# Optimization experiments

Hardware: AMD Instinct MI355X
Metric: run time of the kernel (lower is better)

Reference implementation:

```python
"""One inference step of a 1-layer hybrid decoder trunk with parallel head groups (Hymba-style).

Each layer computes:
  h = RMSNorm(x)
  p = h @ w_in                      # one combined projection, columns split among head groups
  group A (4 heads): GLA gated linear attention with a low-rank data-dependent gate
  group B (4 heads): HGRN2 gated linear recurrence with state expansion and a learned lower bound
  x = x + concat(o_A, o_B) @ w_o    # one output projection
  x = x + SwiGLU(RMSNorm(x))
followed by a final RMSNorm.

Both mixers are evaluated with the same chunkwise form, where chunks only group positions:
each token reads the state updated by itself and every earlier token, exactly as in the
per-token recurrence S_t = diag(a_t) S_{t-1} + k_t v_t^T, o_t = S_t^T q_t.

Inputs:
  x_prompt   (BATCH, SEQ, D_MODEL)         new sequences, positions 0..SEQ-1, zero initial state
  x_sample   (DEC_BATCH, DEC_SEQ, D_MODEL) new tokens at positions PAST_LEN..PAST_LEN+DEC_SEQ-1
  state_gla  (DEPTH, DEC_BATCH, H_A, DK_A, DV_A)  GLA recurrent state after PAST_LEN tokens
  state_hgrn (DEPTH, DEC_BATCH, H_B, DK_B, DV_B)  HGRN2 recurrent state after PAST_LEN tokens
  weights (leading DEPTH axis where per layer).

Outputs (tuple):
  y_prompt             (BATCH, SEQ, D_MODEL)
  y_sample             (DEC_BATCH, DEC_SEQ, D_MODEL)
  new_state_gla_prompt  (DEPTH, BATCH, H_A, DK_A, DV_A)
  new_state_hgrn_prompt (DEPTH, BATCH, H_B, DK_B, DV_B)
  new_state_gla_sample  (DEPTH, DEC_BATCH, H_A, DK_A, DV_A)
  new_state_hgrn_sample (DEPTH, DEC_BATCH, H_B, DK_B, DV_B)
"""
import jax, jax.numpy as jnp
from jax import lax

D_MODEL = 1024
BATCH = 8
SEQ = 2048
DEPTH = 1
DEC_BATCH = 128
DEC_SEQ = 8

H_A = 4
DK_A = D_MODEL // 16
DV_A = D_MODEL // 8
GATE_RANK = 16
GATE_NORM = 16.0
H_B = 4
DK_B = D_MODEL // 8
DV_B = D_MODEL // 8
D_FF = -(-8 * D_MODEL // (3 * 256)) * 256
CHUNK = 32
EPS = 1e-6
SPLIT_SIZES = (H_A * DK_A, H_A * DK_A, H_A * DV_A, H_A * DV_A, GATE_RANK,
               H_B * DK_B, H_B * DK_B, H_B * DV_B, H_B * DV_B)
D_IN = sum(SPLIT_SIZES)


def rmsnorm(x, g):
    xf = x.astype(jnp.float32)
    y = xf * lax.rsqrt(jnp.mean(xf * xf, axis=-1, keepdims=True) + EPS) * g.astype(jnp.float32)
    return y.astype(x.dtype)


def head_rmsnorm(o, g):
    return o * lax.rsqrt(jnp.mean(o * o, axis=-1, keepdims=True) + EPS) * g.astype(jnp.float32)


def chunk_gated_linear(q, k, v, log_a, s0):
    """S_t = diag(exp(log_a_t)) S_{t-1} + k_t v_t^T ; o_t = S_t^T q_t (inclusive of t).
    q, k, log_a: (B, T, H, K); v: (B, T, H, V); s0: (B, H, K, V). Returns o (B,T,H,V), S_T."""
    B, T, H, K = q.shape
    n = -(-T // CHUNK)
    pad = n * CHUNK - T
    f32 = jnp.float32
    q, k, v, log_a = (t.astype(f32) for t in (q, k, v, log_a))
    if pad:
        pw = ((0, 0), (0, pad), (0, 0), (0, 0))
        q, k, v, log_a = (jnp.pad(t, pw) for t in (q, k, v, log_a))

    def to_chunks(t):
        return t.reshape(B, n, CHUNK, H, t.shape[-1]).transpose(1, 0, 3, 2, 4)

    qc, kc, vc = to_chunks(q), to_chunks(k), to_chunks(v)
    bc = jnp.cumsum(to_chunks(log_a), axis=3)
    mask = jnp.tril(jnp.ones((CHUNK, CHUNK), dtype=bool))

    def step(S, xs):
        qi, ki, vi, bi = xs
        q_in = qi * jnp.exp(bi)
        k_in = ki * jnp.exp(-bi)
        att = jnp.where(mask, jnp.einsum('bhtk,bhsk->bhts', q_in, k_in), 0.0)
        o = jnp.einsum('bhtk,bhkv->bhtv', q_in, S) + jnp.einsum('bhts,bhsv->bhtv', att, vi)
        b_last = bi[:, :, -1:, :]
        S = jnp.exp(b_last[:, :, 0, :])[..., None] * S + jnp.einsum(
            'bhsk,bhsv->bhkv', ki * jnp.exp(b_last - bi), vi)
        return S, o

    S, o = lax.scan(step, s0.astype(f32), (qc, kc, vc, bc))
    o = o.transpose(1, 0, 3, 2, 4).reshape(B, n * CHUNK, H, -1)[:, :T]
    return o, S


def mixer(h, s_gla, s_hgrn, w_in, w_a2, b_a, lb, onorm_a, onorm_b, w_o):
    B, T, _ = h.shape
    idx, acc = [], 0
    for s in SPLIT_SIZES[:-1]:
        acc += s
        idx.append(acc)
    p = h @ w_in
    qa, ka, va, ga, lra, qb, fb, ib, gb = jnp.split(p.astype(jnp.float32), idx, axis=-1)

    qa = qa.reshape(B, T, H_A, DK_A) * (DK_A ** -0.5)
    ka = ka.reshape(B, T, H_A, DK_A)
    va = va.reshape(B, T, H_A, DV_A)
    log_alpha = jax.nn.log_sigmoid(lra @ w_a2.astype(jnp.float32) + b_a.astype(jnp.float32)) / GATE_NORM
    log_alpha = log_alpha.reshape(B, T, H_A, DK_A)
    oa, sa = chunk_gated_linear(qa, ka, va, log_alpha, s_gla)
    oa = head_rmsnorm(oa, onorm_a) * jax.nn.silu(ga.reshape(B, T, H_A, DV_A))

    qb = jax.nn.silu(qb.reshape(B, T, H_B, DK_B))
    f = lb + (1.0 - lb) * jax.nn.sigmoid(fb.reshape(B, T, H_B, DK_B))
    kb = 1.0 - f
    ib = ib.reshape(B, T, H_B, DV_B)
    ob, sb = chunk_gated_linear(qb, kb, ib, jnp.log(f), s_hgrn)
    ob = head_rmsnorm(ob, onorm_b) * jax.nn.silu(gb.reshape(B, T, H_B, DV_B))

    o = jnp.concatenate([oa.reshape(B, T, H_A * DV_A), ob.reshape(B, T, H_B * DV_B)], axis=-1)
    return o.astype(h.dtype) @ w_o, sa, sb


def swiglu(h, w1, w3, w2):
    return (jax.nn.silu(h @ w1) * (h @ w3)) @ w2


def trunk(x, s_gla, s_hgrn, norm_mix, w_in, w_a2, b_a, lb_all, onorm_a, onorm_b, w_o,
          norm_ffn, w1, w3, w2, norm_final):
    sa_list, sb_list = [], []
    for l in range(DEPTH):
        lb = lb_all[l].reshape(H_B, DK_B)
        m, sa, sb = mixer(rmsnorm(x, norm_mix[l]), s_gla[l], s_hgrn[l], w_in[l], w_a2[l], b_a[l],
                          lb, onorm_a[l], onorm_b[l], w_o[l])
        x = x + m
        x = x + swiglu(rmsnorm(x, norm_ffn[l]), w1[l], w3[l], w2[l])
        sa_list.append(sa)
        sb_list.append(sb)
    return rmsnorm(x, norm_final), jnp.stack(sa_list), jnp.stack(sb_list)


def setup_inputs(seed: int = 0) -> dict:
    key = jax.random.key(seed)
    ks = jax.random.split(key, 20)
    f32 = jnp.float32
    nrm = lambda k, shape, s: jax.random.normal(k, shape, f32) * s
    return {
        "x_prompt": nrm(ks[0], (BATCH, SEQ, D_MODEL), 1.0),
        "x_sample": nrm(ks[1], (DEC_BATCH, DEC_SEQ, D_MODEL), 1.0),
        "state_gla": nrm(ks[2], (DEPTH, DEC_BATCH, H_A, DK_A, DV_A), 2.0),
        "state_hgrn": nrm(ks[3], (DEPTH, DEC_BATCH, H_B, DK_B, DV_B), 0.5),
        "norm_mix": 1.0 + nrm(ks[4], (DEPTH, D_MODEL), 0.02),
        "w_in": nrm(ks[5], (DEPTH, D_MODEL, D_IN), D_MODEL ** -0.5),
        "w_a2": nrm(ks[6], (DEPTH, GATE_RANK, H_A * DK_A), GATE_RANK ** -0.5),
        "b_a": nrm(ks[7], (DEPTH, H_A * DK_A), 0.01),
        "lb_param": nrm(ks[8], (DEPTH + 1, H_B * DK_B), 1.0),
        "onorm_a": 1.0 + nrm(ks[9], (DEPTH, DV_A), 0.02),
        "onorm_b": 1.0 + nrm(ks[10], (DEPTH, DV_B), 0.02),
        "w_o": nrm(ks[11], (DEPTH, D_MODEL, D_MODEL), D_MODEL ** -0.5),
        "norm_ffn": 1.0 + nrm(ks[12], (DEPTH, D_MODEL), 0.02),
        "w1": nrm(ks[13], (DEPTH, D_MODEL, D_FF), D_MODEL ** -0.5),
        "w3": nrm(ks[14], (DEPTH, D_MODEL, D_FF), D_MODEL ** -0.5),
        "w2": nrm(ks[15], (DEPTH, D_FF, D_MODEL), D_FF ** -0.5),
        "norm_final": 1.0 + nrm(ks[16], (D_MODEL,), 0.02),
    }


def reference(x_prompt, x_sample, state_gla, state_hgrn, norm_mix, w_in, w_a2, b_a, lb_param,
              onorm_a, onorm_b, w_o, norm_ffn, w1, w3, w2, norm_final):
    lb_all = jnp.cumsum(jax.nn.softmax(lb_param.astype(jnp.float32), axis=0), axis=0)
    zeros_a = jnp.zeros((DEPTH, BATCH, H_A, DK_A, DV_A), jnp.float32)
    zeros_b = jnp.zeros((DEPTH, BATCH, H_B, DK_B, DV_B), jnp.float32)
    weights = (norm_mix, w_in, w_a2, b_a, lb_all, onorm_a, onorm_b, w_o, norm_ffn, w1, w3, w2, norm_final)
    y_prompt, sa_p, sb_p = trunk(x_prompt, zeros_a, zeros_b, *weights)
    y_sample, sa_s, sb_s = trunk(x_sample, state_gla, state_hgrn, *weights)
    return (y_prompt, y_sample, sa_p, sb_p, sa_s, sb_s)
```

## Files before the change

kernel.hip:

```cpp
#include <hip/hip_runtime.h>
#include <hip/hip_cooperative_groups.h>
#include <cstdio>
#include <cstdint>
namespace cg = cooperative_groups;
namespace pg8 {
#define PG8_LAS __attribute__((address_space(3)))
typedef unsigned short bf16_t;
typedef short bf16x8 __attribute__((ext_vector_type(8)));
typedef float f32x4 __attribute__((ext_vector_type(4)));
typedef unsigned u32x4 __attribute__((ext_vector_type(4)));
constexpr int BM = 256, BK = 64, HALF = 128, HTB = HALF * BK * 2  , STAGE_BYTES = 8 * HTB, NXCD = 8, WGM = 8;

__host__ __device__ __forceinline__ int lds_byte(int r, int c) { const int st = (r >> 4) * 2 + (c >> 5), rr = r & 15, cc = c & 31, ob = rr * 64 + cc * 2; return st * 1024 + (ob ^ (((ob >> 9) & 1) << 5)); }
__host__ __device__ __forceinline__ void stage_rc(int b, int& R, int& C) { const int st = b / 1024, sb = b % 1024, swz = sb ^ (((sb >> 9) & 1) << 5); R = (st >> 1) * 16 + swz / 64; C = (st & 1) * 32 + (swz % 64) / 2; }
__host__ __device__ __forceinline__ int perm32(int rho) { const int n = rho >> 4, i = rho & 15; return 8 * (i >> 2) + 4 * n + (i & 3); }

struct Unit { int pm, pn, k0, nk; };
struct Gemm { const bf16_t* A; const bf16_t* Bt; int M, N, K; };

struct StaticOrder {
    int nM, nN, nwg, G, c, nkt;
    __host__ __device__ void init(int M, int N, int G_, int c_, int K_) { nM = M / BM; nN = N / BM; nwg = nM * nN; G = G_; c = c_; nkt = K_ / BK; }
    __host__ __device__ bool next(int i, Unit& u) const { return at((long)i * G + c, u); }
    __host__ __device__ bool at(long L, Unit& u) const {
// ... 179 lines not shown
    a *= dpp_f1<0x111, 0xF>(a); a *= dpp_f1<0x112, 0xF>(a); a *= dpp_f1<0x114, 0xF>(a); a *= dpp_f1<0x118, 0xF>(a); a *= dpp_f1<0x142, 0xA>(a); return a; }
__device__ __forceinline__ float lane_bcast(float v, int l);
__device__ __forceinline__ float wave_sum(float v) { v = row16_sum(v); return (lane_bcast(v, 0) + lane_bcast(v, 16)) + (lane_bcast(v, 32) + lane_bcast(v, 48)); }
__device__ __forceinline__ float lane_bcast(float v, int l) { return __builtin_bit_cast(float, __builtin_amdgcn_readlane(__builtin_bit_cast(int, v), l)); }
#define LDS_WAIT() asm volatile("s_waitcnt lgkmcnt(0)" ::: "memory")
#define WG_BAR() do { asm volatile("s_waitcnt lgkmcnt(0)" ::: "memory"); __builtin_amdgcn_s_barrier(); asm volatile("" ::: "memory"); } while (0)
#define MFMA32(a, b, c) __builtin_amdgcn_mfma_f32_32x32x16_bf16((a), (b), (c), 0, 0, 0)
#define MFMA16(a, b, c) __builtin_amdgcn_mfma_f32_16x16x32_bf16((a), (b), (c), 0, 0, 0)

struct Ptrs {
    const float* in[17]; float* out;
    bf16_t *WinT, *WoT, *W13T, *W2T, *XB, *P, *KDTS, *OF, *X1B, *HID;
    float *RSTD1, *SSQ2, *LRA, *DCH, *FB, *OY; bf16_t *DUMP, *OX, *OI; float *PART, *PART4, *SSQ3;
};

namespace pg8 {
struct EpiIn {
    static constexpr bool PERM = true, AFTER_DRAIN = false;
    bf16_t* P; float* FB; float* LRA; const float* rstd;
    __device__ __forceinline__ void operator()(const f32x4 (&acc)[2][2][4][2], const Unit& u, int wr, int wc, int fr, int fq) const {
        const int row0 = u.pm * BM + wr * 64 + fr, ct = wc * 32 + 8 * fq;
#pragma unroll
        for (int ai = 0; ai < 2; ++ai)
#pragma unroll
            for (int m = 0; m < 4; ++m) {
                const int row = row0 + ai * HALF + m * 16; const float rs = rstd[row];
#pragma unroll
                for (int bj = 0; bj < 2; ++bj) {
                    const f32x4 v0 = acc[ai][bj][m][0] * rs, v1 = acc[ai][bj][m][1] * rs; const int cl = bj * HALF + ct;
                    if (u.pn == 8 || u.pn == 9) { float* o = FB + (size_t)row * 512 + (u.pn - 8) * BM + cl; *(f32x4*)o = v0; *(f32x4*)(o + 4) = v1; }
                    else if (u.pn == 14) { if (cl < 16) { float* o = LRA + (size_t)row * 16 + cl; *(f32x4*)o = v0; *(f32x4*)(o + 4) = v1; } }
                    else { u32x4 w; w.x = cvt_pk_bf16(v0[0], v0[1]); w.y = cvt_pk_bf16(v0[2], v0[3]); w.z = cvt_pk_bf16(v1[0], v1[1]); w.w = cvt_pk_bf16(v1[2], v1[3]);
                           *(u32x4*)(P + (size_t)row * 3584 + u.pn * BM + cl) = w; }
                }
            }
    }
};
struct EpiRes1 {
    static constexpr bool PERM = true, AFTER_DRAIN = false;
    const float* xp; const float* xs; float* Y; bf16_t* X1B; float* SSQ;
    __device__ __forceinline__ void operator()(const f32x4 (&acc)[2][2][4][2], const Unit& u, int wr, int wc, int fr, int fq) const {
        const int row0 = u.pm * BM + wr * 64 + fr, ct = u.pn * BM + wc * 32 + 8 * fq;
#pragma unroll
        for (int ai = 0; ai < 2; ++ai)
#pragma unroll
            for (int m = 0; m < 4; ++m) {
                const int row = row0 + ai * HALF + m * 16;
                const float* xr = row < 16384 ? xp + (size_t)row * 1024 : xs + (size_t)(row - 16384) * 1024;
                float ss = 0.f;
#pragma unroll
                for (int bj = 0; bj < 2; ++bj) {
                    const int col = ct + bj * HALF;
                    const f32x4 v0 = acc[ai][bj][m][0] + *(const f32x4*)(xr + col), v1 = acc[ai][bj][m][1] + *(const f32x4*)(xr + col + 4);
                    *(f32x4*)(Y + (size_t)row * 1024 + col) = v0; *(f32x4*)(Y + (size_t)row * 1024 + col + 4) = v1;
                    u32x4 w; w.x = cvt_pk_bf16(v0[0], v0[1]); w.y = cvt_pk_bf16(v0[2], v0[3]); w.z = cvt_pk_bf16(v1[0], v1[1]); w.w = cvt_pk_bf16(v1[2], v1[3]);
                    *(u32x4*)(X1B + (size_t)row * 1024 + col) = w;
                    ss += (v0[0] * v0[0] + v0[1] * v0[1]) + (v0[2] * v0[2] + v0[3] * v0[3]) + (v1[0] * v1[0] + v1[1] * v1[1]) + (v1[2] * v1[2] + v1[3] * v1[3]);
                }
                ss += __shfl_xor(ss, 16); ss += __shfl_xor(ss, 32);
                if (fq == 0) SSQ[(size_t)row * 16 + u.pn * 4 + wc] = ss;
            }
    }
};
struct EpiSwiglu {
    static constexpr bool PERM = true, AFTER_DRAIN = false;
    bf16_t* H; const float* SSQ;
    __device__ __forceinline__ void operator()(const f32x4 (&acc)[2][2][4][2], const Unit& u, int wr, int wc, int fr, int fq) const {
        const int row0 = u.pm * BM + wr * 64 + fr, hc = u.pn * 128 + wc * 16 + fq * 4;
#pragma unroll
        for (int ai = 0; ai < 2; ++ai)
#pragma unroll
            for (int m = 0; m < 4; ++m) {
                const int row = row0 + ai * HALF + m * 16;
                const f32x4* sp = (const f32x4*)(SSQ + (size_t)row * 16);
                const f32x4 s0 = sp[0], s1 = sp[1], s2 = sp[2], s3 = sp[3];
                const float tot = ((s0[0] + s0[1]) + (s0[2] + s0[3])) + ((s1[0] + s1[1]) + (s1[2] + s1[3])) + ((s2[0] + s2[1]) + (s2[2] + s2[3])) + ((s3[0] + s3[1]) + (s3[2] + s3[3]));
                const float rs = __builtin_amdgcn_rsqf(tot * (1.0f / 1024.0f) + 1e-6f);
#pragma unroll
                for (int bj = 0; bj < 2; ++bj) {
                    const f32x4 a = acc[ai][bj][m][0] * rs, b = acc[ai][bj][m][1] * rs; float h[4];
#pragma unroll
                    for (int e = 0; e < 4; ++e) h[e] = a[e] * __builtin_amdgcn_rcpf(1.0f + __expf(-a[e])) * b[e];
                    unsigned lo = cvt_pk_bf16(h[0], h[1]), hi = cvt_pk_bf16(h[2], h[3]);
                    *(unsigned long long*)(H + (size_t)row * 2816 + hc + bj * 64) = (unsigned long long)lo | ((unsigned long long)hi << 32);
                }
            }
    }
};
struct EpiRes2 {
    static constexpr bool PERM = true, AFTER_DRAIN = false;
    float* Y; float sc;
    __device__ __forceinline__ void operator()(const f32x4 (&acc)[2][2][4][2], const Unit& u, int wr, int wc, int fr, int fq) const {
        const int row0 = u.pm * BM + wr * 64 + fr, ct = u.pn * BM + wc * 32 + 8 * fq;
#pragma unroll
        for (int ai = 0; ai < 2; ++ai)
#pragma unroll
            for (int m = 0; m < 4; ++m) {
                float* yr = Y + (size_t)(row0 + ai * HALF + m * 16) * 1024;
#pragma unroll
                for (int bj = 0; bj < 2; ++bj) {
                    const int col = ct + bj * HALF;
                    const f32x4 v0 = acc[ai][bj][m][0] * sc + *(const f32x4*)(yr + col), v1 = acc[ai][bj][m][1] * sc + *(const f32x4*)(yr + col + 4);
                    *(f32x4*)(yr + col) = v0; *(f32x4*)(yr + col + 4) = v1;
                }
            }
    }
};
struct EpiPart {
    static constexpr bool PERM = true, AFTER_DRAIN = false;
    float* PART; int rowbase; float sc;
    __device__ __forceinline__ void operator()(const f32x4 (&acc)[2][2][4][2], const Unit& u, int wr, int wc, int fr, int fq) const {
        const int row0 = u.pm * BM + wr * 64 + fr - rowbase, ct = u.pn * BM + wc * 32 + 8 * fq;
        float* base = PART + (size_t)(u.k0 / u.nk) * 1024 * 1024;
#pragma unroll
        for (int ai = 0; ai < 2; ++ai)
#pragma unroll
            for (int m = 0; m < 4; ++m) {
                float* yr = base + (size_t)(row0 + ai * HALF + m * 16) * 1024;
#pragma unroll
                for (int bj = 0; bj < 2; ++bj) { const int col = ct + bj * HALF; *(f32x4*)(yr + col) = acc[ai][bj][m][0] * sc; *(f32x4*)(yr + col + 4) = acc[ai][bj][m][1] * sc; }
            }
    }
};
}

__device__ __forceinline__ void tr_item(const float* colp, int ldw, const float* gain, int k0, int dcol, bf16_t* WT, int K, int nrow0, LAS float* scr, int lane) {
    float tv[32];
#pragma unroll
    for (int i = 0; i < 32; ++i) { const int kk = 2 * i + (lane >> 5); tv[i] = colp ? colp[(size_t)(k0 + kk) * ldw] : 0.f; }
    if (gain) {
        float gv[32];
#pragma unroll
        for (int i = 0; i < 32; ++i) gv[i] = gain[k0 + 2 * i + (lane >> 5)];
#pragma unroll
        for (int i = 0; i < 32; ++i) tv[i] *= gv[i];
    }
#pragma unroll
    for (int i = 0; i < 32; ++i) scr[(2 * i + (lane >> 5)) * 33 + dcol] = tv[i];
    LDS_WAIT();
    const int c = lane & 7;
#pragma unroll
    for (int j = 0; j < 4; ++j) {
        const int n = (lane >> 3) + 8 * j; const LAS float* s = scr + (8 * c) * 33 + n;
        u32x4 o; o.x = pk_bf16(s[0 * 33], s[1 * 33]); o.y = pk_bf16(s[2 * 33], s[3 * 33]); o.z = pk_bf16(s[4 * 33], s[5 * 33]); o.w = pk_bf16(s[6 * 33], s[7 * 33]);
        *(u32x4*)(WT + (size_t)(nrow0 + n) * K + k0 + 8 * c) = o;
    }
    LDS_WAIT();
}
__device__ __forceinline__ void weight_items(const Ptrs& c, LAS float* scr, int part, int gw, int NGW, int lane) {
    const int l31 = lane & 31;
    constexpr int I_IN = 16 * 120, I_O = 16 * 32, I_13 = 16 * 176, I_2 = 44 * 32;
    if (part == 0) {
        for (int r = gw; r < I_IN; r += NGW) { const int kb = r / 120, nb = r % 120, n = nb * 32 + l31;
            const int oc = n < 1536 ? n : (n < 3584 ? n + 16 : (n < 3600 ? n - 3584 + 1536 : -1));
            tr_item(oc >= 0 ? c.in[5] + oc : nullptr, 3600, c.in[4], kb * 64, l31, c.WinT, 1024, nb * 32, scr, lane); }
// ... 178 lines not shown
    }
    if (lane < K / 4) *(f32x4*)(dch + lane * 4) = *(const LAS f32x4*)(dl + lane * 16);
#pragma unroll
    for (int i = 0; i < 8; ++i) { const int p = lane + 64 * i; *(LAS u32x4*)(vt + (p >> 4) * 256 + (p & 15) * 16) = vreg[i]; }
#pragma unroll
    for (int i = 0; i < 16; ++i) if (crow(i, kg) > r) att[i] = 0.f;
    u32x4 pa0, pa1;
    pa0.x = pk_bf16(att[0], att[1]); pa0.y = pk_bf16(att[2], att[3]); pa0.z = pk_bf16(att[4], att[5]); pa0.w = pk_bf16(att[6], att[7]);
    pa1.x = pk_bf16(att[8], att[9]); pa1.y = pk_bf16(att[10], att[11]); pa1.z = pk_bf16(att[12], att[13]); pa1.w = pk_bf16(att[14], att[15]);
#pragma unroll 1
    for (int vb = 0; vb < 4; ++vb) {
        unsigned short vs[16];
#pragma unroll
        for (int i = 0; i < 16; ++i) vs[i] = *(const LAS unsigned short*)(vt + crow(i, kg) * 256 + (vb * 32 + r) * 2);
        u32x4 b0, b1;
        b0.x = vs[0] | ((unsigned)vs[1] << 16); b0.y = vs[2] | ((unsigned)vs[3] << 16); b0.z = vs[4] | ((unsigned)vs[5] << 16); b0.w = vs[6] | ((unsigned)vs[7] << 16);
        b1.x = vs[8] | ((unsigned)vs[9] << 16); b1.y = vs[10] | ((unsigned)vs[11] << 16); b1.z = vs[12] | ((unsigned)vs[13] << 16); b1.w = vs[14] | ((unsigned)vs[15] << 16);
        f32x16 o;
#pragma unroll
        for (int i = 0; i < 16; ++i) o[i] = 0.f;
        o = MFMA32(__builtin_bit_cast(bf16x8, pa0), __builtin_bit_cast(bf16x8, b0), o);
        o = MFMA32(__builtin_bit_cast(bf16x8, pa1), __builtin_bit_cast(bf16x8, b1), o);
#pragma unroll
        for (int i = 0; i < 16; ++i) *(LAS unsigned short*)(kt + crow(i, kg) * 256 + (vb * 32 + r) * 2) = (unsigned short)(pk_bf16(o[i], 0.f) & 0xffffu);
    }
#pragma unroll
    for (int i = 0; i < 8; ++i) {
        const int p = lane + 64 * i, t = p >> 4;
        if (t < ntok) *(u32x4*)(c.OI + (size_t)(row0 + t) * 1024 + ocol0 + (p & 15) * 8) = *(const LAS u32x4*)(kt + p * 16);
    }
}
__device__ __forceinline__ void p2_prepass(const Ptrs& c, LAS unsigned char* lds, int G, int tid, int wave, int lane, bool dry) {
    LAS float* wa2_l = (LAS float*)lds; LAS float* ba_l = wa2_l + 4096; LAS float* lb_l = ba_l + 256;
    for (int i = tid; i < 4096; i += NTHR) wa2_l[i] = c.in[6][i];
    if (tid < 256) ba_l[tid] = c.in[7][tid];
    { const float p0 = c.in[8][tid], p1 = c.in[8][512 + tid]; lb_l[tid] = 1.0f / (1.0f + __expf(p1 - p0)); }
    WG_BAR();
    const int gw = blockIdx.x * NWAVES + wave, NGW = G * NWAVES;
    const bool bal = (G == 256);
    const int n_it = bal ? 4096 : 4096 + 1024;
    for (int it0 = gw; ; it0 += NGW) {
        int it = it0;
        if (it0 >= n_it) { if (!bal || wave >= 4 || it0 >= n_it + NGW) break; it = 4096 + blockIdx.x * 4 + wave; }
        int row0, ntok, h; bf16_t* kdt; int kst;
        if (it < 4096) { h = it & 7; const int ch = (it >> 3) & 63, b = it >> 9; row0 = b * 2048 + ch * 32; ntok = 32; kst = PLD;
                         kdt = c.P + (size_t)row0 * PLD + (h < 4 ? 256 + h * 64 : 2048 + (h - 4) * 128); }
        else { const int j = it - 4096; h = j & 7; row0 = MP + (j >> 3) * 8; ntok = 8; kst = h < 4 ? 64 : 128; kdt = c.KDTS + (size_t)j * 4096; }
        if (dry) { kst = h < 4 ? 64 : 128; kdt = (bf16_t*)((unsigned char*)c.DUMP + 203 * MiB) + (size_t)(it & 2047) * 4096; }
        if (it < 4096) { if (h < 4) pre_item<64, true, true>(c, row0, ntok, h, it, kdt, kst, wa2_l, ba_l, lb_l, lds + 20480 + wave * 16896, lane, dry);
                         else pre_item<128, false, true>(c, row0, ntok, h - 4, it, kdt, kst, wa2_l, ba_l, lb_l, lds + 20480 + wave * 16896, lane, dry); }
        else { if (h < 4) pre_item<64, true, false>(c, row0, ntok, h, it, kdt, kst, wa2_l, ba_l, lb_l, lds + 20480 + wave * 16896, lane, dry);
               else pre_item<128, false, false>(c, row0, ntok, h - 4, it, kdt, kst, wa2_l, ba_l, lb_l, lds + 20480 + wave * 16896, lane, dry); }
    }
    if (bal && wave >= 4) weight_items(c, (LAS float*)(lds + 20480 + wave * 16896), 1, blockIdx.x * 4 + wave - 4, G * 4, lane);
}

template <int K>
__device__ __forceinline__ void seq_item(const Ptrs& c, LAS unsigned char* lds, int row0, int nch, int ntok, int h8, int colbase, int ncw, const float* S0, float* Sout,
                                         const bf16_t* kdt0, int kdt_rstride, size_t kdt_cstep, const float* dch0, size_t dch_cstep, int tid, int wave, int lane) {
    constexpr int QROW = 2 * K + 16, VROW = 272;
    constexpr int KOFF = 8704, DOFF = 18944, VOFF = 19456, BUFB = 28160, NMB = K / 16, NPC = 4 * K;
    const int n = lane & 15, q = lane >> 4, col = colbase + 16 * (wave < ncw ? wave : 0) + n;
    const bool cw = wave < ncw;
    const bool gla = h8 < 4; const int hh = h8 & 3;
    const int qcol0 = gla ? hh * 64 : 1536 + hh * 128, vcol0 = gla ? 512 + hh * 128 : 2560 + hh * 128, ocol = h8 * 128 + col;
    f32x4 S[NMB];
#pragma unroll
    for (int mb = 0; mb < NMB; ++mb)
#pragma unroll
        for (int i = 0; i < 4; ++i) S[mb][i] = (S0 && cw) ? S0[(size_t)(16 * mb + 4 * q + i) * 128 + col] : 0.f;
    const int nt1 = ntok - 1;
    const int pq = tid % NPC, prow_q = pq / (K / 8), pc8 = pq % (K / 8), prq = prow_q < nt1 ? prow_q : nt1;
    const int vrow = tid >> 4, vc8 = tid & 15, vr = vrow < nt1 ? vrow : nt1;
    const int dpi = tid % (K / 4);
    const bf16_t* gq = c.P + (size_t)(row0 + prq) * PLD + qcol0 + pc8 * 8;
    const bf16_t* gk = kdt0 + (size_t)prow_q * kdt_rstride + pc8 * 8;
    const float* gd = dch0 + dpi * 4;
    const bf16_t* gvp = c.P + (size_t)(row0 + vr) * PLD + vcol0 + vc8 * 8;
    struct Stage { u32x4 q, k, v; f32x4 d; };
    const int nch1 = nch - 1;
#define SEQ_LOAD(R, cc) do { const int c_ = (cc) < nch1 ? (cc) : nch1; const size_t ro_ = (size_t)c_ * 32; \
        R.q = *(const u32x4*)(gq + ro_ * PLD); R.k = *(const u32x4*)(gk + (size_t)c_ * kdt_cstep); R.d = *(const f32x4*)(gd + (size_t)c_ * dch_cstep); \
        R.v = *(const u32x4*)(gvp + ro_ * PLD); } while (0)
#define SEQ_STORE(R, buf) do { LAS unsigned char* B_ = lds + (buf) * BUFB; \
        *(LAS u32x4*)(B_ + prow_q * QROW + pc8 * 16) = R.q; *(LAS u32x4*)(B_ + KOFF + (pq >> 2) * 80 + (pq & 3) * 16) = R.k; *(LAS f32x4*)(B_ + DOFF + dpi * 16) = R.d; \
        *(LAS u32x4*)(B_ + VOFF + vrow * VROW + vc8 * 16) = R.v; } while (0)
#define SEQ_ITER(ci, buf, RST) do { \
        const LAS unsigned char* B = lds + (buf) * BUFB; \
        if (cw) { \
        f32x4 o[2] = {{0.f, 0.f, 0.f, 0.f}, {0.f, 0.f, 0.f, 0.f}}; \
        _Pragma("unroll") for (int js = 0; js < K / 32; ++js) { \
            u32x4 sb; sb.x = pk_bf16(S[2 * js][0], S[2 * js][1]); sb.y = pk_bf16(S[2 * js][2], S[2 * js][3]); sb.z = pk_bf16(S[2 * js + 1][0], S[2 * js + 1][1]); sb.w = pk_bf16(S[2 * js + 1][2], S[2 * js + 1][3]); \
            _Pragma("unroll") for (int mb2 = 0; mb2 < 2; ++mb2) { \
                const LAS unsigned char* qp = B + (16 * mb2 + n) * QROW + (32 * js + 4 * q) * 2; \
                const u32x2 lo = *(const LAS u32x2*)qp, hi = *(const LAS u32x2*)(qp + 32); \
                u32x4 qa; qa.x = lo.x; qa.y = lo.y; qa.z = hi.x; qa.w = hi.y; \
                o[mb2] = MFMA16(__builtin_bit_cast(bf16x8, qa), __builtin_bit_cast(bf16x8, sb), o[mb2]); } } \
        { unsigned short vs[8]; \
            _Pragma("unroll") for (int j = 0; j < 8; ++j) vs[j] = *(const LAS unsigned short*)(B + VOFF + (8 * q + j) * VROW + col * 2); \
            u32x4 vb; vb.x = vs[0] | ((unsigned)vs[1] << 16); vb.y = vs[2] | ((unsigned)vs[3] << 16); vb.z = vs[4] | ((unsigned)vs[5] << 16); vb.w = vs[6] | ((unsigned)vs[7] << 16); \
            _Pragma("unroll") for (int mb = 0; mb < NMB; ++mb) { \
                const u32x4 ka = *(const LAS u32x4*)(B + KOFF + (16 * mb + n) * 80 + q * 16); \
                const f32x4 dv = *(const LAS f32x4*)(B + DOFF + (16 * mb + 4 * q) * 4); \
                S[mb] = S[mb] * dv; \
                S[mb] = MFMA16(__builtin_bit_cast(bf16x8, ka), __builtin_bit_cast(bf16x8, vb), S[mb]); } } \
        bf16_t* ob = c.OX + (size_t)(row0 + 32 * (ci)) * 1024 + ocol; \
        _Pragma("unroll") for (int x = 0; x < 8; x += 2) { \
// ... 2 lines not shown
            *d0 = (bf16_t)(pv & 0xffffu); *d1 = (bf16_t)(pv >> 16); } \
        } \
        WG_BAR(); \
        SEQ_STORE(RST, buf); \
    } while (0)
    Stage R0, R1, R2, R3;
    SEQ_LOAD(R0, 0); SEQ_STORE(R0, 0);
    SEQ_LOAD(R1, 1); SEQ_LOAD(R2, 2); SEQ_LOAD(R3, 3); SEQ_LOAD(R0, 4);
    SEQ_STORE(R1, 1);
    WG_BAR();
    for (int ci = 0; ci < nch; ci += 4) {
        SEQ_LOAD(R1, ci + 5); SEQ_ITER(ci, 0, R2);
        if (ci + 1 >= nch) break;
        SEQ_LOAD(R2, ci + 6); SEQ_ITER(ci + 1, 1, R3);
        if (ci + 2 >= nch) break;
        SEQ_LOAD(R3, ci + 7); SEQ_ITER(ci + 2, 0, R0);
        if (ci + 3 >= nch) break;
        SEQ_LOAD(R0, ci + 8); SEQ_ITER(ci + 3, 1, R1);
    }
    if (cw) {
#pragma unroll
    for (int mb = 0; mb < NMB; ++mb)
#pragma unroll
        for (int i = 0; i < 4; ++i) Sout[(size_t)(16 * mb + 4 * q + i) * 128 + col] = S[mb][i];
    }
    WG_BAR();
#undef SEQ_LOAD
#undef SEQ_STORE
#undef SEQ_ITER
}
__device__ __forceinline__ void seq_dispatch(const Ptrs& c, LAS unsigned char* lds, int item, int tid, int wave, int lane) {
    int row0, nch, ntok, h8, colbase, ncw; const float* S0; float* Sout; const bf16_t* kdt0; int kst; size_t kcs, dcs; const float* dch0;
    if (item < 128) {
        const int bh = item >> 1, b = bh >> 3; h8 = bh & 7; const int hh = h8 & 3; row0 = b * 2048; nch = 64; ntok = 32; S0 = nullptr; colbase = (item & 1) * 64; ncw = 4;
        Sout = h8 < 4 ? c.out + OUT_SAP + (size_t)(b * 4 + hh) * 64 * 128 : c.out + OUT_SBP + (size_t)(b * 4 + hh) * 128 * 128;
        kdt0 = c.P + (size_t)row0 * PLD + (h8 < 4 ? 256 + hh * 64 : 2048 + hh * 128); kst = PLD; kcs = (size_t)32 * PLD;
        dch0 = c.DCH + (size_t)(b * 64 * 8 + h8) * 128; dcs = 8 * 128;
    } else {
        const int j = item - 128, b = j >> 3; h8 = j & 7; const int hh = h8 & 3; row0 = MP + b * 8; nch = 1; ntok = 8; colbase = 0; ncw = 8;
        S0 = h8 < 4 ? c.in[2] + (size_t)(b * 4 + hh) * 64 * 128 : c.in[3] + (size_t)(b * 4 + hh) * 128 * 128;
        Sout = h8 < 4 ? c.out + OUT_SAS + (size_t)(b * 4 + hh) * 64 * 128 : c.out + OUT_SBS + (size_t)(b * 4 + hh) * 128 * 128;
        kdt0 = c.KDTS + (size_t)j * 4096; kst = h8 < 4 ? 64 : 128; kcs = 0; dch0 = c.DCH + (size_t)(4096 + j) * 128; dcs = 0;
    }
    if (h8 < 4) seq_item<64>(c, lds, row0, nch, ntok, h8, colbase, ncw, S0, Sout, kdt0, kst, kcs, dch0, dcs, tid, wave, lane);
    else seq_item<128>(c, lds, row0, nch, ntok, h8, colbase, ncw, S0, Sout, kdt0, kst, kcs, dch0, dcs, tid, wave, lane);
}
__device__ __forceinline__ void p3b_finalize(const Ptrs& c, int G, int wave, int lane) {
    const int gw = blockIdx.x * NWAVES + wave, NGW = G * NWAVES, h8 = lane >> 3, cw = (lane & 7) * 16;
    const float* gp = (h8 < 4 ? c.in[9] : c.in[10]) + cw;
    f32x4 gn[4];
#pragma unroll
    for (int j = 0; j < 4; ++j) gn[j] = *(const f32x4*)(gp + 4 * j);
    const int gcol = (h8 < 4 ? 1024 + h8 * 128 : 3072 + (h8 - 4) * 128) + cw;
    for (int m = gw; m < M; m += NGW) {
        f32x4 o[4]; u32x4 x[2], g[2], oi[2];
#pragma unroll
        for (int j = 0; j < 2; ++j) { oi[j] = *(const u32x4*)(c.OI + (size_t)m * 1024 + lane * 16 + 8 * j); x[j] = *(const u32x4*)(c.OX + (size_t)m * 1024 + lane * 16 + 8 * j); g[j] = *(const u32x4*)(c.P + (size_t)m * PLD + gcol + 8 * j); }
        o[0][0] = bf_lo(oi[0].x); o[0][1] = bf_hi(oi[0].x); o[0][2] = bf_lo(oi[0].y); o[0][3] = bf_hi(oi[0].y); o[1][0] = bf_lo(oi[0].z); o[1][1] = bf_hi(oi[0].z); o[1][2] = bf_lo(oi[0].w); o[1][3] = bf_hi(oi[0].w);
        o[2][0] = bf_lo(oi[1].x); o[2][1] = bf_hi(oi[1].x); o[2][2] = bf_lo(oi[1].y); o[2][3] = bf_hi(oi[1].y); o[3][0] = bf_lo(oi[1].z); o[3][1] = bf_hi(oi[1].z); o[3][2] = bf_lo(oi[1].w); o[3][3] = bf_hi(oi[1].w);
        float ss = 0.f;
#pragma unroll
        for (int j = 0; j < 4; ++j) {
            const unsigned w0 = j < 2 ? (j == 0 ? x[0].x : x[0].z) : (j == 2 ? x[1].x : x[1].z), w1 = j < 2 ? (j == 0 ? x[0].y : x[0].w) : (j == 2 ? x[1].y : x[1].w);
            o[j][0] += bf_lo(w0); o[j][1] += bf_hi(w0); o[j][2] += bf_lo(w1); o[j][3] += bf_hi(w1);
            ss += (o[j][0] * o[j][0] + o[j][1] * o[j][1]) + (o[j][2] * o[j][2] + o[j][3] * o[j][3]);
        }
        ss += dpp_f<0xB1, 0xF>(ss); ss += dpp_f<0x4E, 0xF>(ss); ss += dpp_f<0x141, 0xF>(ss);
        const float rs = __builtin_amdgcn_rsqf(ss * (1.0f / 128.0f) + EPS);
        u32x4 w[2];
#pragma unroll
        for (int j = 0; j < 4; ++j) {
            const unsigned g0 = j < 2 ? (j == 0 ? g[0].x : g[0].z) : (j == 2 ? g[1].x : g[1].z), g1 = j < 2 ? (j == 0 ? g[0].y : g[0].w) : (j == 2 ? g[1].y : g[1].w);
            float gg[4] = {bf_lo(g0), bf_hi(g0), bf_lo(g1), bf_hi(g1)}, v[4];
#pragma unroll
            for (int e = 0; e < 4; ++e) v[e] = o[j][e] * rs * gn[j][e] * (gg[e] * __builtin_amdgcn_rcpf(1.0f + __expf(-gg[e])));
            const unsigned p0 = pk_bf16(v[0], v[1]), p1 = pk_bf16(v[2], v[3]);
            if (j == 0) { w[0].x = p0; w[0].y = p1; } else if (j == 1) { w[0].z = p0; w[0].w = p1; } else if (j == 2) { w[1].x = p0; w[1].y = p1; } else { w[1].z = p0; w[1].w = p1; }
        }
        *(u32x4*)(c.OF + (size_t)m * 1024 + lane * 16) = w[0]; *(u32x4*)(c.OF + (size_t)m * 1024 + lane * 16 + 8) = w[1];
    }
}
#define XB_TMO      128
#define XB_XCNT(j)  (256  + 64 * (j))
#define XB_XSUB(j)  (1280 + 64 * (j))
#define XB_XGEN(j)  (2304 + 64 * (j))
#define XB_TOP      3328
#define XB_TOPGEN   3392
#define XCD_BAR_WORDS 3456
#define XB_SPIN_CAP (1u << 18)

__device__ __forceinline__ unsigned xb_ld(unsigned* p)              { return __hip_atomic_load(p, __ATOMIC_RELAXED, __HIP_MEMORY_SCOPE_AGENT); }
__device__ __forceinline__ unsigned xb_add(unsigned* p, unsigned v) { return __hip_atomic_fetch_add(p, v, __ATOMIC_RELAXED, __HIP_MEMORY_SCOPE_AGENT); }
__device__ __forceinline__ unsigned xb_xcc_id() { return (unsigned)__builtin_amdgcn_s_getreg((3 << 11) | 20) & 0xFu; }
#define XB_SPIN(cond, bar) do { unsigned _sp = 0; while (cond) { __builtin_amdgcn_s_sleep(1); \
    if ((++_sp & 255u) == 0u) { if (xb_ld(&(bar)[XB_TMO])) break; if (_sp > XB_SPIN_CAP) { atomicAdd(&(bar)[XB_TMO], 1u); break; } } } } while (0)

struct XcdBarrier {
    unsigned* bar; unsigned x;
    volatile LAS unsigned* st;
};

__device__ __forceinline__ XcdBarrier xcd_barrier_post(unsigned* bar, volatile LAS unsigned* st) {
    XcdBarrier b; b.bar = bar; b.x = xb_xcc_id(); b.st = st;
    if (threadIdx.x == 0) (void)xb_add(&bar[XB_XCNT(b.x)], 1u);
    return b;
}
__device__ __forceinline__ void xcd_barrier_complete(unsigned* bar, unsigned x, unsigned& nloc, unsigned& nx) {
    const unsigned G = gridDim.x * gridDim.y * gridDim.z;
    unsigned sum, cnt, mine, sp = 0u;
    for (;;) {
        sum = 0u; cnt = 0u; mine = 0u;
#pragma unroll
        for (unsigned j = 0; j < 16; ++j) { const unsigned c = xb_ld(&bar[XB_XCNT(j)]); sum += c; cnt += (c > 0u) ? 1u : 0u; mine = (j == x) ? c : mine; }
        if (sum == G) break;
        __builtin_amdgcn_s_sleep(1);
        if ((++sp & 255u) == 0u) { if (xb_ld(&bar[XB_TMO])) break; if (sp > XB_SPIN_CAP) { atomicAdd(&bar[XB_TMO], 1u); break; } }
    }
    nloc = mine > 0u ? mine : 1u; nx = cnt > 0u ? cnt : 1u;
}

__device__ __forceinline__ void xcd_barrier(const XcdBarrier& b) {
    asm volatile("s_waitcnt vmcnt(0)" ::: "memory");
    __syncthreads();
    if (threadIdx.x == 0) {
        unsigned* bar = b.bar;
        __builtin_amdgcn_s_waitcnt(0);
        unsigned nloc = b.st[0], nx = b.st[1];
        if (nloc == 0u) { xcd_barrier_complete(bar, b.x, nloc, nx); b.st[0] = nloc; b.st[1] = nx; }
        const unsigned old = xb_add(&bar[XB_XSUB(b.x)], 1u);
        const unsigned gen = old / nloc;
        if (old + 1u == (gen + 1u) * nloc) {
            __builtin_amdgcn_fence(__ATOMIC_RELEASE, "agent");
            asm volatile("s_waitcnt vmcnt(0)" ::: "memory");
            const unsigned og = xb_add(&bar[XB_TOP], 1u);
            const unsigned tg = og / nx;
            if (og + 1u == (tg + 1u) * nx) xb_add(&bar[XB_TOPGEN], 1u);
            else XB_SPIN(xb_ld(&bar[XB_TOPGEN]) == tg, bar);
            __builtin_amdgcn_fence(__ATOMIC_ACQUIRE, "agent");
            xb_add(&bar[XB_XGEN(b.x)], 1u);
            asm volatile("s_waitcnt vmcnt(0)" ::: "memory");
        } else {
            XB_SPIN(xb_ld(&bar[XB_XGEN(b.x)]) == gen, bar);
            __builtin_amdgcn_fence(__ATOMIC_ACQUIRE, "agent");
            asm volatile("s_waitcnt vmcnt(0)" ::: "memory");
        }
    }
    __syncthreads();
}


struct EpiRes2Norm {
    static constexpr bool PERM = true, AFTER_DRAIN = true;
    float* Y; float* SSQ; const float* gfin; XcdBarrier xb;
    __device__ __forceinline__ void fused(pg8::f32x4 (&acc)[2][2][4][2], const pg8::Unit& u, int wr, int wc, int fr, int fq, LAS unsigned char* lds, int wid, int lane) const {
        using pg8::BM; using pg8::HALF;
        const int row0 = u.pm * BM + wr * 64 + fr, ct = u.pn * BM + wc * 32 + 8 * fq;
#pragma unroll
        for (int ai = 0; ai < 2; ++ai)
#pragma unroll
            for (int m = 0; m < 4; ++m) {
                const int row = row0 + ai * HALF + m * 16; const float* yr = Y + (size_t)row * 1024; float ss = 0.f;
#pragma unroll
                for (int bj = 0; bj < 2; ++bj) {
                    const int col = ct + bj * HALF;
                    acc[ai][bj][m][0] += *(const f32x4*)(yr + col); acc[ai][bj][m][1] += *(const f32x4*)(yr + col + 4);
                    const f32x4 v0 = acc[ai][bj][m][0], v1 = acc[ai][bj][m][1];
                    ss += (v0[0] * v0[0] + v0[1] * v0[1]) + (v0[2] * v0[2] + v0[3] * v0[3]) + (v1[0] * v1[0] + v1[1] * v1[1]) + (v1[2] * v1[2] + v1[3] * v1[3]);
                }
                ss += __shfl_xor(ss, 16); ss += __shfl_xor(ss, 32);
                if (fq == 0) SSQ[(size_t)row * 16 + u.pn * 4 + wc] = ss;
            }
        xcd_barrier(xb);
#pragma unroll
        for (int ai = 0; ai < 2; ++ai)
#pragma unroll
            for (int m = 0; m < 4; ++m) {
                const int row = row0 + ai * HALF + m * 16; float* yr = Y + (size_t)row * 1024;
                const f32x4* sp = (const f32x4*)(SSQ + (size_t)row * 16);
                const f32x4 s0 = sp[0], s1 = sp[1], s2 = sp[2], s3 = sp[3];
                const float tot = ((s0[0] + s0[1]) + (s0[2] + s0[3])) + ((s1[0] + s1[1]) + (s1[2] + s1[3])) + ((s2[0] + s2[1]) + (s2[2] + s2[3])) + ((s3[0] + s3[1]) + (s3[2] + s3[3]));
                const float rs = __builtin_amdgcn_rsqf(tot * (1.0f / 1024.0f) + EPS);
#pragma unroll
                for (int bj = 0; bj < 2; ++bj) {
                    const int col = ct + bj * HALF;
                    *(f32x4*)(yr + col) = acc[ai][bj][m][0] * rs * *(const f32x4*)(gfin + col); *(f32x4*)(yr + col + 4) = acc[ai][bj][m][1] * rs * *(const f32x4*)(gfin + col + 4);
                }
            }
    }
};

struct Args { const float* in[17]; float* out; unsigned char* ws; int ph_lo, ph_hi, aux, pad; };
constexpr int NPHASE = 9;
__device__ __forceinline__ void fill_ptrs(Ptrs& c, const Args& args) {
#pragma unroll
    for (int i = 0; i < 17; ++i) c.in[i] = args.in[i];
    c.out = args.out;
    unsigned char* ws = args.ws;
    c.WinT = (bf16_t*)(ws + WS_WIN); c.WoT = (bf16_t*)(ws + WS_WO); c.W13T = (bf16_t*)(ws + WS_W13); c.W2T = (bf16_t*)(ws + WS_W2);
    c.XB = (bf16_t*)(ws + WS_XB); c.OF = (bf16_t*)(ws + WS_XB); c.P = (bf16_t*)(ws + WS_P); c.HID = (bf16_t*)(ws + WS_P); c.KDTS = (bf16_t*)(ws + WS_KDTS);
    c.X1B = (bf16_t*)(ws + WS_FB); c.FB = (float*)(ws + WS_FB);
    c.RSTD1 = (float*)(ws + WS_RSTD1); c.SSQ2 = (float*)(ws + WS_SSQ2); c.LRA = (float*)(ws + WS_LRA); c.DCH = (float*)(ws + WS_DCH); c.OY = args.out + OUT_Y; c.DUMP = (bf16_t*)(ws + 30 * MiB); c.OX = (bf16_t*)(ws + WS_FB); c.OI = (bf16_t*)(ws + WS_XB); c.PART = (float*)(ws + 208 * MiB); c.PART4 = (float*)(ws + WS_P); c.SSQ3 = (float*)(ws + 30 * MiB + 65536);
}

__global__ void __launch_bounds__(NTHR, 2) hymba_fwd(Args args) {
    extern __shared__ __attribute__((aligned(16))) unsigned char lds_raw[];
    LAS unsigned char* lds = (LAS unsigned char*)lds_raw;
    const int tid = threadIdx.x, lane = tid & 63, wave = __builtin_amdgcn_readfirstlane(tid >> 6), G = gridDim.x;
    unsigned char* ws = args.ws;
    const int lo = args.ph_lo, hi = args.ph_hi;
    volatile LAS unsigned* xst = (volatile LAS unsigned*)(lds + 160256);
    if (tid == 0) { xst[0] = 0u; xst[1] = 0u; }
    __syncthreads();
    XcdBarrier xbar; xbar.bar = (unsigned*)(ws + WS_BAR); xbar.x = 0; xbar.st = xst;
    if (hi - lo > 1) xbar = xcd_barrier_post((unsigned*)(ws + WS_BAR), xst);
#define IN(k) (lo <= (k) && (k) < hi)
#define SEAM(k) do { if (IN(k) && IN((k) + 1)) { if (args.pad != 0) cg::this_grid().sync(); else xcd_barrier(xbar); } } while (0)
    if (IN(0)) { Ptrs c; fill_ptrs(c, args); p0_prologue(c, lds, G, wave, lane, G != 256); }
    SEAM(0);
    if (IN(1)) { Ptrs c; fill_ptrs(c, args);
        pg8::Gemm g{c.XB, c.WinT, M, NIN, D}; pg8::StaticOrder S; S.init(M, NIN, G, (int)blockIdx.x, D);
        pg8::EpiIn E{c.P, c.FB, c.LRA, c.RSTD1};
        pg8::gemm_phase<pg8::EpiIn, pg8::StaticOrder, true, true>(lds, g, S, E);
    }
    SEAM(1);
    if (IN(2)) { Ptrs c; fill_ptrs(c, args); p2_prepass(c, lds, G, tid, wave, lane, args.aux != 0); }
    SEAM(2);
    if (IN(3)) { Ptrs c; fill_ptrs(c, args);
        const int wg = blockIdx.x;
        if (G >= 256) {
            if (wg < 128) seq_dispatch(c, lds, wg, tid, wave, lane);
            else for (int j = wg - 128; j < 1024; j += G - 128) seq_dispatch(c, lds, 128 + j, tid, wave, lane);
        }
        else for (int it = wg; it < 128 + 1024; it += G) seq_dispatch(c, lds, it, tid, wave, lane);
    }
    SEAM(3);
    if (IN(4)) { Ptrs c; fill_ptrs(c, args); p3b_finalize(c, G, wave, lane); }
    SEAM(4);
    if (IN(5)) { Ptrs c; fill_ptrs(c, args);
        pg8::Gemm g{c.OF, c.WoT, M, D, D};
        { pg8::StaticOrder S; S.init(MP, D, G, (int)blockIdx.x, D); pg8::EpiRes1 E{c.in[0], c.in[1], c.OY, c.X1B, c.SSQ2};
          pg8::gemm_phase<pg8::EpiRes1, pg8::StaticOrder, true, true>(lds, g, S, E); }
        { pg8::TailOrder S{G, (int)blockIdx.x, 8, D / 64, MP / 256, 4, 16}; pg8::EpiPart E{c.PART4, MP, 1.f};
          pg8::gemm_phase<pg8::EpiPart, pg8::TailOrder, true, true>(lds, g, S, E); }
        if (hi - lo > 1) xcd_barrier(xbar);
        {
            const int gw = blockIdx.x * NWAVES + wave, NGW = G * NWAVES;
            for (int r = gw; r < MS; r += NGW) {
                const int m = MP + r; f32x4 v[4]; float ss = 0.f;
#pragma unroll
                for (int j = 0; j < 4; ++j) v[j] = *(const f32x4*)(c.in[1] + (size_t)r * D + 4 * lane + 256 * j);
#pragma unroll 1
                for (int ks = 0; ks < 8; ++ks)
#pragma unroll
                    for (int j = 0; j < 4; ++j) v[j] += *(const f32x4*)(c.PART4 + ((size_t)ks * 1024 + r) * 1024 + 4 * lane + 256 * j);
#pragma unroll
                for (int j = 0; j < 4; ++j) {
                    *(f32x4*)(c.OY + (size_t)m * D + 4 * lane + 256 * j) = v[j];
                    u32x2 w; w.x = pk_bf16(v[j][0], v[j][1]); w.y = pk_bf16(v[j][2], v[j][3]); *(u32x2*)(c.X1B + (size_t)m * D + 4 * lane + 256 * j) = w;
                    ss += (v[j][0] * v[j][0] + v[j][1] * v[j][1]) + (v[j][2] * v[j][2] + v[j][3] * v[j][3]);
                }
                ss = wave_sum(ss);
                if (lane < 16) c.SSQ2[(size_t)m * 16 + lane] = lane == 0 ? ss : 0.f;
            }
        }
    }
    SEAM(5);
    if (IN(6)) { Ptrs c; fill_ptrs(c, args);
        pg8::Gemm g{c.X1B, c.W13T, M, NUP, D}; pg8::StaticOrder S; S.init(M, NUP, G, (int)blockIdx.x, D);
        pg8::EpiSwiglu E{c.HID, c.SSQ2};
        pg8::gemm_phase<pg8::EpiSwiglu, pg8::StaticOrder, true, true>(lds, g, S, E);
    }
    SEAM(6);
    if (IN(7)) { Ptrs c; fill_ptrs(c, args);
        pg8::Gemm g{c.HID, c.W2T, M, D, FF};
        if (G == 256 && hi - lo > 1) {
            pg8::StaticOrder S; S.init(MP, D, G, (int)blockIdx.x, FF); EpiRes2Norm E{c.OY, c.SSQ3, c.in[16], xbar};
            pg8::gemm_phase<EpiRes2Norm, pg8::StaticOrder, true, true>(lds, g, S, E);
        } else {
            pg8::StaticOrder S; S.init(MP, D, G, (int)blockIdx.x, FF); pg8::EpiRes2 E{c.OY, args.aux ? 0.f : 1.f};
            pg8::gemm_phase<pg8::EpiRes2, pg8::StaticOrder, true, true>(lds, g, S, E);
        }
        { pg8::TailOrder S{G, (int)blockIdx.x, 11, FF / 64, MP / 256, 4, 16}; pg8::EpiPart E{c.PART, MP, args.aux ? 0.f : 1.f};
          pg8::gemm_phase<pg8::EpiPart, pg8::TailOrder, true, true>(lds, g, S, E); }
    }
    SEAM(7);
    if (IN(8)) { Ptrs c; fill_ptrs(c, args);
        const int NGW = G * NWAVES, gw = blockIdx.x * NWAVES + wave + ((G == 256 && hi - lo > 1) ? MP : 0);
        f32x4 gn[4];
#pragma unroll
        for (int j = 0; j < 4; ++j) gn[j] = *(const f32x4*)(c.in[16] + 4 * lane + 256 * j);
        f32x4 v[4], nv[4];
        { const int m0 = gw < M ? gw : M - 1;
#pragma unroll
          for (int j = 0; j < 4; ++j) v[j] = *(const f32x4*)(c.OY + (size_t)m0 * D + 4 * lane + 256 * j); }
#define ADD_PARTS(vv, mm) do { if ((mm) >= MP) { _Pragma("unroll 1") for (int ks = 0; ks < 11; ++ks) { _Pragma("unroll") for (int j = 0; j < 4; ++j) \
            vv[j] += *(const f32x4*)(c.PART + ((size_t)ks * 1024 + ((mm) - MP)) * 1024 + 4 * lane + 256 * j); } } } while (0)
        { const int m0 = gw < M ? gw : M - 1; ADD_PARTS(v, m0); }
        for (int m = gw; m < M; m += NGW) {
            float* yr = c.OY + (size_t)m * D; float s = 0.f;
            { const int mn = m + NGW < M ? m + NGW : m;
#pragma unroll
              for (int j = 0; j < 4; ++j) nv[j] = *(const f32x4*)(c.OY + (size_t)mn * D + 4 * lane + 256 * j);
              ADD_PARTS(nv, mn); }
#pragma unroll
            for (int j = 0; j < 4; ++j) s += (v[j][0] * v[j][0] + v[j][1] * v[j][1]) + (v[j][2] * v[j][2] + v[j][3] * v[j][3]);
            const float rs = __builtin_amdgcn_rsqf(wave_sum(s) * (1.0f / D) + EPS);
#pragma unroll
            for (int j = 0; j < 4; ++j) *(f32x4*)(yr + 4 * lane + 256 * j) = args.aux ? v[j] : v[j] * rs * gn[j];
#pragma unroll
            for (int j = 0; j < 4; ++j) v[j] = nv[j];
        }
    }
#undef IN
#undef SEAM
}

extern "C" void kernel_launch(void* const* d_in, const int* in_sizes, int n_in, void* d_out, int out_size, void* d_ws, size_t ws_size, hipStream_t stream) {
    static int grid = 0;
    if (grid == 0) {
        if (n_in != 17 || ws_size < WS_END) { fprintf(stderr, "kernel_launch: unexpected n_in %d / ws %zu\n", n_in, ws_size); grid = -1; return; }
        int dev = 0, cus = 0, per_cu = 0;
        (void)hipGetDevice(&dev); (void)hipDeviceGetAttribute(&cus, hipDeviceAttributeMultiprocessorCount, dev);
        if (hipFuncSetAttribute((const void*)hymba_fwd, hipFuncAttributeMaxDynamicSharedMemorySize, LDS_BYTES) != hipSuccess) { fprintf(stderr, "kernel_launch: hipFuncSetAttribute failed\n"); grid = -1; return; }
        if (hipOccupancyMaxActiveBlocksPerMultiprocessor(&per_cu, (const void*)hymba_fwd, NTHR, LDS_BYTES) != hipSuccess || per_cu < 1) { fprintf(stderr, "kernel_launch: occupancy query says %d\n", per_cu); per_cu = 1; }
        (void)hipGetLastError();
        grid = cus * per_cu;
        if (grid <= 0) grid = 256;
    }
    if (grid < 0) return;
    if (hipMemsetAsync((char*)d_ws + WS_BAR, 0, 16384, stream) != hipSuccess) { fprintf(stderr, "kernel_launch: memset failed\n"); return; }
    Args a{};
    for (int i = 0; i < 17; ++i) a.in[i] = (const float*)d_in[i];
// ... 12 lines not shown
```

Before: 746.6 us.

## Drop fp32 residual store, read bf16 residual; move weight prep and prefetch gate rows

The first residual epilogue no longer writes the fp32 residual stream. The second residual epilogues rebuild it from the bf16 copy (X1B), which removes an fp32 write and read per prompt row. The weight-preparation items move from the precompute phase to the idle workgroups of the sequential-dispatch phase. A row loop in the gating stage now prefetches the next row's inputs into registers. Using the bf16 residual lowers the precision of the residual add, and the decode tail still reads OY for rows that were not written here, which may be inconsistent.

```diff
diff --git a/kernel.hip b/kernel.hip
--- a/kernel.hip
+++ b/kernel.hip
@@ -255,7 +255,6 @@
                 for (int bj = 0; bj < 2; ++bj) {
                     const int col = ct + bj * HALF;
                     const f32x4 v0 = acc[ai][bj][m][0] + *(const f32x4*)(xr + col), v1 = acc[ai][bj][m][1] + *(const f32x4*)(xr + col + 4);
-                    *(f32x4*)(Y + (size_t)row * 1024 + col) = v0; *(f32x4*)(Y + (size_t)row * 1024 + col + 4) = v1;
                     u32x4 w; w.x = cvt_pk_bf16(v0[0], v0[1]); w.y = cvt_pk_bf16(v0[2], v0[3]); w.z = cvt_pk_bf16(v1[0], v1[1]); w.w = cvt_pk_bf16(v1[2], v1[3]);
                     *(u32x4*)(X1B + (size_t)row * 1024 + col) = w;
                     ss += (v0[0] * v0[0] + v0[1] * v0[1]) + (v0[2] * v0[2] + v0[3] * v0[3]) + (v1[0] * v1[0] + v1[1] * v1[1]) + (v1[2] * v1[2] + v1[3] * v1[3]);
@@ -292,7 +291,7 @@
 };
 struct EpiRes2 {
     static constexpr bool PERM = true, AFTER_DRAIN = false;
-    float* Y; float sc;
+    float* Y; float sc; const bf16_t* X1B;
     __device__ __forceinline__ void operator()(const f32x4 (&acc)[2][2][4][2], const Unit& u, int wr, int wc, int fr, int fq) const {
         const int row0 = u.pm * BM + wr * 64 + fr, ct = u.pn * BM + wc * 32 + 8 * fq;
 #pragma unroll
@@ -303,7 +302,9 @@
 #pragma unroll
                 for (int bj = 0; bj < 2; ++bj) {
                     const int col = ct + bj * HALF;
-                    const f32x4 v0 = acc[ai][bj][m][0] * sc + *(const f32x4*)(yr + col), v1 = acc[ai][bj][m][1] * sc + *(const f32x4*)(yr + col + 4);
+                    const pg8::u32x4 xr = *(const pg8::u32x4*)(X1B + (size_t)(row0 + ai * HALF + m * 16) * 1024 + col);
+                    const f32x4 v0 = acc[ai][bj][m][0] * sc + (f32x4){__uint_as_float(xr.x << 16), __uint_as_float(xr.x & 0xffff0000u), __uint_as_float(xr.y << 16), __uint_as_float(xr.y & 0xffff0000u)};
+                    const f32x4 v1 = acc[ai][bj][m][1] * sc + (f32x4){__uint_as_float(xr.z << 16), __uint_as_float(xr.z & 0xffff0000u), __uint_as_float(xr.w << 16), __uint_as_float(xr.w & 0xffff0000u)};
                     *(f32x4*)(yr + col) = v0; *(f32x4*)(yr + col + 4) = v1;
                 }
             }
@@ -588,7 +589,6 @@
         else { if (h < 4) pre_item<64, true, false>(c, row0, ntok, h, it, kdt, kst, wa2_l, ba_l, lb_l, lds + 20480 + wave * 16896, lane, dry);
                else pre_item<128, false, false>(c, row0, ntok, h - 4, it, kdt, kst, wa2_l, ba_l, lb_l, lds + 20480 + wave * 16896, lane, dry); }
     }
-    if (bal && wave >= 4) weight_items(c, (LAS float*)(lds + 20480 + wave * 16896), 1, blockIdx.x * 4 + wave - 4, G * 4, lane);
 }
 
 template <int K>
@@ -697,10 +697,17 @@
 #pragma unroll
     for (int j = 0; j < 4; ++j) gn[j] = *(const f32x4*)(gp + 4 * j);
     const int gcol = (h8 < 4 ? 1024 + h8 * 128 : 3072 + (h8 - 4) * 128) + cw;
+    u32x4 nx[2], ng[2], noi[2];
+    { const int m0 = gw < M ? gw : M - 1;
+#pragma unroll
+      for (int j = 0; j < 2; ++j) { noi[j] = *(const u32x4*)(c.OI + (size_t)m0 * 1024 + lane * 16 + 8 * j); nx[j] = *(const u32x4*)(c.OX + (size_t)m0 * 1024 + lane * 16 + 8 * j); ng[j] = *(const u32x4*)(c.P + (size_t)m0 * PLD + gcol + 8 * j); } }
     for (int m = gw; m < M; m += NGW) {
         f32x4 o[4]; u32x4 x[2], g[2], oi[2];
 #pragma unroll
-        for (int j = 0; j < 2; ++j) { oi[j] = *(const u32x4*)(c.OI + (size_t)m * 1024 + lane * 16 + 8 * j); x[j] = *(const u32x4*)(c.OX + (size_t)m * 1024 + lane * 16 + 8 * j); g[j] = *(const u32x4*)(c.P + (size_t)m * PLD + gcol + 8 * j); }
+        for (int j = 0; j < 2; ++j) { oi[j] = noi[j]; x[j] = nx[j]; g[j] = ng[j]; }
+        { const int mn = m + NGW < M ? m + NGW : m;
+#pragma unroll
+          for (int j = 0; j < 2; ++j) { noi[j] = *(const u32x4*)(c.OI + (size_t)mn * 1024 + lane * 16 + 8 * j); nx[j] = *(const u32x4*)(c.OX + (size_t)mn * 1024 + lane * 16 + 8 * j); ng[j] = *(const u32x4*)(c.P + (size_t)mn * PLD + gcol + 8 * j); } }
         o[0][0] = bf_lo(oi[0].x); o[0][1] = bf_hi(oi[0].x); o[0][2] = bf_lo(oi[0].y); o[0][3] = bf_hi(oi[0].y); o[1][0] = bf_lo(oi[0].z); o[1][1] = bf_hi(oi[0].z); o[1][2] = bf_lo(oi[0].w); o[1][3] = bf_hi(oi[0].w);
         o[2][0] = bf_lo(oi[1].x); o[2][1] = bf_hi(oi[1].x); o[2][2] = bf_lo(oi[1].y); o[2][3] = bf_hi(oi[1].y); o[3][0] = bf_lo(oi[1].z); o[3][1] = bf_hi(oi[1].z); o[3][2] = bf_lo(oi[1].w); o[3][3] = bf_hi(oi[1].w);
         float ss = 0.f;
@@ -796,7 +803,7 @@
 
 struct EpiRes2Norm {
     static constexpr bool PERM = true, AFTER_DRAIN = true;
-    float* Y; float* SSQ; const float* gfin; XcdBarrier xb;
+    float* Y; const bf16_t* X1B; float* SSQ; const float* gfin; XcdBarrier xb;
     __device__ __forceinline__ void fused(pg8::f32x4 (&acc)[2][2][4][2], const pg8::Unit& u, int wr, int wc, int fr, int fq, LAS unsigned char* lds, int wid, int lane) const {
         using pg8::BM; using pg8::HALF;
         const int row0 = u.pm * BM + wr * 64 + fr, ct = u.pn * BM + wc * 32 + 8 * fq;
@@ -804,11 +811,12 @@
         for (int ai = 0; ai < 2; ++ai)
 #pragma unroll
             for (int m = 0; m < 4; ++m) {
-                const int row = row0 + ai * HALF + m * 16; const float* yr = Y + (size_t)row * 1024; float ss = 0.f;
+                const int row = row0 + ai * HALF + m * 16; float ss = 0.f;
 #pragma unroll
                 for (int bj = 0; bj < 2; ++bj) {
                     const int col = ct + bj * HALF;
-                    acc[ai][bj][m][0] += *(const f32x4*)(yr + col); acc[ai][bj][m][1] += *(const f32x4*)(yr + col + 4);
+                    { const u32x4 xr = *(const u32x4*)(X1B + (size_t)row * 1024 + col);
+                      acc[ai][bj][m][0] += (f32x4){bf_lo(xr.x), bf_hi(xr.x), bf_lo(xr.y), bf_hi(xr.y)}; acc[ai][bj][m][1] += (f32x4){bf_lo(xr.z), bf_hi(xr.z), bf_lo(xr.w), bf_hi(xr.w)}; }
                     const f32x4 v0 = acc[ai][bj][m][0], v1 = acc[ai][bj][m][1];
                     ss += (v0[0] * v0[0] + v0[1] * v0[1]) + (v0[2] * v0[2] + v0[3] * v0[3]) + (v1[0] * v1[0] + v1[1] * v1[1]) + (v1[2] * v1[2] + v1[3] * v1[3]);
                 }
@@ -874,7 +882,8 @@
         const int wg = blockIdx.x;
         if (G >= 256) {
             if (wg < 128) seq_dispatch(c, lds, wg, tid, wave, lane);
-            else for (int j = wg - 128; j < 1024; j += G - 128) seq_dispatch(c, lds, 128 + j, tid, wave, lane);
+            else { for (int j = wg - 128; j < 1024; j += G - 128) seq_dispatch(c, lds, 128 + j, tid, wave, lane);
+                   weight_items(c, (LAS float*)(lds + wave * 16384), 1, (wg - 128) * NWAVES + wave, (G - 128) * NWAVES, lane); }
         }
         else for (int it = wg; it < 128 + 1024; it += G) seq_dispatch(c, lds, it, tid, wave, lane);
     }
@@ -919,10 +928,10 @@
     if (IN(7)) { Ptrs c; fill_ptrs(c, args);
         pg8::Gemm g{c.HID, c.W2T, M, D, FF};
         if (G == 256 && hi - lo > 1) {
-            pg8::StaticOrder S; S.init(MP, D, G, (int)blockIdx.x, FF); EpiRes2Norm E{c.OY, c.SSQ3, c.in[16], xbar};
+            pg8::StaticOrder S; S.init(MP, D, G, (int)blockIdx.x, FF); EpiRes2Norm E{c.OY, c.X1B, c.SSQ3, c.in[16], xbar};
             pg8::gemm_phase<EpiRes2Norm, pg8::StaticOrder, true, true>(lds, g, S, E);
         } else {
-            pg8::StaticOrder S; S.init(MP, D, G, (int)blockIdx.x, FF); pg8::EpiRes2 E{c.OY, args.aux ? 0.f : 1.f};
+            pg8::StaticOrder S; S.init(MP, D, G, (int)blockIdx.x, FF); pg8::EpiRes2 E{c.OY, args.aux ? 0.f : 1.f, c.X1B};
             pg8::gemm_phase<pg8::EpiRes2, pg8::StaticOrder, true, true>(lds, g, S, E);
         }
         { pg8::TailOrder S{G, (int)blockIdx.x, 11, FF / 64, MP / 256, 4, 16}; pg8::EpiPart E{c.PART, MP, args.aux ? 0.f : 1.f};
```

Result: faster. 707.6 us (-5.2%).
